# Kernel optimization log

Measured on AMD Instinct MI355X. Metric: run time of the kernel, lower is better.

Reference implementation:

```python
import math
import jax
import jax.numpy as jnp
from jax import lax
import numpy as np

D_MODEL = 1024
BATCH = 8
SEQ = 4096
DEPTH = 2

CTX_LEN = 256
GRID_W = 64
ROPE_BASE = 10000.0
F32 = jnp.float32
NEG_INF = -1e30
LN_EPS = 1e-6

HY_W = 256
HY_ORDER = 2
HY_DIRS = 2
HY_EMB = 33
HY_FFN = 64
HY_MIN_DECAY = math.log(1e-2) / 1.5
HY_MAX_DECAY = math.log(1e-2) / 0.3

SWA_HEADS = 4
SWA_KV = 2
SWA_HD = 64
SWA_WIN = 128
SWA_BLOCK = 128

RW_HEADS = 4
RW_HD = 64
RW_W = RW_HEADS * RW_HD
RW_DECAY_R = 64
RW_AAA_R = 64
RW_GATE_R = 128
RW_GN_EPS = 64e-5

DF_HEADS = 4
DF_HD = 32
DF_VD = 2 * DF_HD
DF_W = DF_HEADS * DF_VD
DF_BLOCK = 128

N_BRANCH = 4
BR_W = 256
D_FF = 2816
DN_ALPHA = (2 * DEPTH) ** 0.25
DN_BETA = (8 * DEPTH) ** -0.25

SWA_SIZES = (SWA_HEADS * SWA_HD, SWA_KV * SWA_HD, SWA_KV * SWA_HD)
RW_SIZES = (RW_W, RW_W, RW_W, RW_DECAY_R, RW_DECAY_R, RW_AAA_R, RW_GATE_R, RW_GATE_R)
DF_SIZES = (DF_W, DF_W, DF_W)
IN_SIZES = (3 * HY_W, sum(SWA_SIZES), sum(RW_SIZES), sum(DF_SIZES), N_BRANCH * D_MODEL)
IN_COLS = sum(IN_SIZES)


def split_at(t, sizes):
    return jnp.split(t, np.cumsum(sizes)[:-1].tolist(), axis=-1)


def layer_norm(x, g=None, b=None):
    xf = x.astype(F32)
    mu = jnp.mean(xf, -1, keepdims=True)
    var = jnp.mean(jnp.square(xf - mu), -1, keepdims=True)
    y = (xf - mu) * lax.rsqrt(var + LN_EPS)
    if g is not None:
        y = y * g + b
    return y.astype(x.dtype)


def modulate(x, shift, scale):
    return layer_norm(x) * (1 + scale) + shift


def dwconv3(x, w, b):
    xp = jnp.pad(x, ((0, 0), (1, 1), (0, 0)))
    return xp[:, :-2] * w[0] + x * w[1] + xp[:, 2:] * w[2] + b


def axial_rope(x):
    L, d = x.shape[1], x.shape[-1]
    rows = L // GRID_W
    row = jnp.repeat(jnp.arange(rows), GRID_W)
    col = jnp.tile(jnp.arange(GRID_W), rows)
    nf = d // 4
    inv = ROPE_BASE ** (-jnp.arange(nf, dtype=F32) / nf)
    bshape = (L,) + (1,) * (x.ndim - 3) + (nf,)
    xf = x.astype(F32)
    out = []
    for half, pos in enumerate((row, col)):
        ang = (pos.astype(F32)[:, None] * inv[None, :]).reshape(bshape)
        cos, sin = jnp.cos(ang), jnp.sin(ang)
        xh = xf[..., half * 2 * nf:(half + 1) * 2 * nf]
        x1, x2 = xh[..., :nf], xh[..., nf:]
        out += [x1 * cos - x2 * sin, x1 * sin + x2 * cos]
    return jnp.concatenate(out, -1).astype(x.dtype)


def sink_softmax(logit_list, sink_b):
    lead = logit_list[0].shape[:-1]
    z = jnp.concatenate([t.astype(F32) for t in logit_list]
                        + [jnp.broadcast_to(sink_b.astype(F32), lead + (1,))], -1)
    return jax.nn.softmax(z, -1)[..., :-1]


def hyena_spectrum(L, w1, b1, w2, b2, w3, freq):
    t = jnp.linspace(0.0, 1.0, L, dtype=F32)[:, None]
    bands = (HY_EMB - 1) // 2
    w = 2.0 * math.pi * jnp.arange(L, dtype=F32) / L
    fb = jnp.linspace(1e-4, bands - 1, bands, dtype=F32)
    ang = w[:, None] * fb[None, :]
    z = jnp.concatenate([t, jnp.cos(ang), -jnp.sin(ang)], -1)
    fr = freq.astype(F32)
    hdn = jnp.sin(fr * (z @ w1.astype(F32) + b1.astype(F32)))
    hdn = jnp.sin(fr * (hdn @ w2.astype(F32) + b2.astype(F32)))
    filt = (hdn @ w3.astype(F32)).reshape(L, HY_ORDER, HY_DIRS, HY_W)
    deltas = jnp.abs(jnp.linspace(HY_MIN_DECAY, HY_MAX_DECAY, HY_W, dtype=F32))
    filt = filt * jnp.exp(-t * deltas[None, :])[:, None, None, :]
    filt = filt / jnp.sum(jnp.abs(filt), axis=(0, 2), keepdims=True)
    fwd, bwd = filt[:, :, 0], filt[:, :, 1]
    kern = jnp.concatenate([fwd, jnp.zeros_like(fwd[:1]), bwd[:0:-1]], axis=0)
    return jnp.fft.rfft(kern, axis=0)


def fft_longconv(z, kf, bias):
    L = z.shape[1]
    zf = jnp.fft.rfft(z.astype(F32), n=2 * L, axis=1)
    y = jnp.fft.irfft(zf * kf[None], n=2 * L, axis=1)[:, :L]
    return (y + z * bias).astype(z.dtype)


def hyena_mix(p, conv_w, conv_b, kf, bias):
    v, x1, x2 = jnp.split(dwconv3(p, conv_w, conv_b), 3, -1)
    zz = x1 * fft_longconv(v, kf[:, 0], bias[0])
    return x2 * fft_longconv(zz, kf[:, 1], bias[1])


def hyena_branch(p, pc, need_ctx, conv_w, conv_b, fw1, fb1, fw2, fb2, fw3, ffreq, bias):
    kf = hyena_spectrum(p.shape[1], fw1, fb1, fw2, fb2, fw3, ffreq)
    y = hyena_mix(p, conv_w, conv_b, kf, bias)
    yc = None
    if need_ctx:
        kfc = hyena_spectrum(pc.shape[1], fw1, fb1, fw2, fb2, fw3, ffreq)
        yc = hyena_mix(pc, conv_w, conv_b, kfc, bias)
    return y, yc


def swa_latent(q, k, v, kc, vc, sink):
    B, L = q.shape[:2]
    nb = L // SWA_BLOCK
    G = SWA_HEADS // SWA_KV
    scale = SWA_HD ** -0.5
    qb = q.reshape(B, nb, SWA_BLOCK, SWA_KV, G, SWA_HD)

    def band(t):
        tp = jnp.pad(t, ((0, 0), (SWA_BLOCK, SWA_BLOCK), (0, 0), (0, 0)))
        tp = tp.reshape(B, nb + 2, SWA_BLOCK, SWA_KV, SWA_HD)
        return jnp.concatenate([tp[:, :-2], tp[:, 1:-1], tp[:, 2:]], axis=2)

    kb, vb = band(k), band(v)
    s_loc = jnp.einsum('bnqkgd,bnskd->bnkgqs', qb, kb).astype(F32) * scale
    s_ctx = jnp.einsum('bnqkgd,bckd->bnkgqc', qb, kc).astype(F32) * scale
    blk = jnp.arange(nb)[:, None, None]
    qpos = blk * SWA_BLOCK + jnp.arange(SWA_BLOCK)[None, :, None]
    kpos = (blk - 1) * SWA_BLOCK + jnp.arange(3 * SWA_BLOCK)[None, None, :]
    valid = (jnp.abs(kpos - qpos) <= SWA_WIN) & (kpos >= 0) & (kpos < L)
    s_loc = jnp.where(valid[None, :, None, None], s_loc, NEG_INF)
    p = sink_softmax([s_loc, s_ctx], sink.reshape(SWA_KV, G)[:, :, None, None])
    nl = 3 * SWA_BLOCK
    o = (jnp.einsum('bnkgqs,bnskd->bnqkgd', p[..., :nl].astype(v.dtype), vb)
         + jnp.einsum('bnkgqc,bckd->bnqkgd', p[..., nl:].astype(v.dtype), vc))
    return o.reshape(B, L, SWA_HEADS * SWA_HD)


def swa_context(qc, kc, vc, sink):
    B, C = qc.shape[:2]
    G = SWA_HEADS // SWA_KV
    qg = qc.reshape(B, C, SWA_KV, G, SWA_HD)
    s = jnp.einsum('bqkgd,bckd->bkgqc', qg, kc).astype(F32) * SWA_HD ** -0.5
    p = sink_softmax([s], sink.reshape(SWA_KV, G)[:, :, None, None])
    o = jnp.einsum('bkgqc,bckd->bqkgd', p.astype(vc.dtype), vc)
    return o.reshape(B, C, SWA_HEADS * SWA_HD)


def swa_branch(p, pc, need_ctx, sink):
    B, L = p.shape[:2]
    C = pc.shape[1]
    q, k, v = split_at(p, SWA_SIZES)
    qc, kc, vc = split_at(pc, SWA_SIZES)
    q = axial_rope(q.reshape(B, L, SWA_HEADS, SWA_HD))
    k = axial_rope(k.reshape(B, L, SWA_KV, SWA_HD))
    v = v.reshape(B, L, SWA_KV, SWA_HD)
    kc = kc.reshape(B, C, SWA_KV, SWA_HD)
    vc = vc.reshape(B, C, SWA_KV, SWA_HD)
    y = swa_latent(q, k, v, kc, vc, sink)
    yc = swa_context(qc.reshape(B, C, SWA_HEADS, SWA_HD), kc, vc, sink) if need_ctx else None
    return y, yc


def rwkv_streams(p, mu, w0, w2, a0, a2, g2, k_k, k_a):
    B, L = p.shape[:2]
    pp = jnp.pad(p, ((0, 0), (1, 1), (0, 0)))
    p = p + (0.5 * (pp[:, :-2] + pp[:, 2:]) - p) * mu
    r, k, v, wd_f, wd_b, ad, gd_f, gd_b = split_at(p, RW_SIZES)

    def heads(t):
        return t.reshape(B, L, RW_HEADS, RW_HD)

    def decay(wd, w0d, w2d):
        wlog = -jax.nn.softplus(-(w0d + jnp.tanh(wd) @ w2d)) - 0.5
        return jnp.exp(-jnp.exp(wlog.astype(F32)))

    a = jax.nn.sigmoid(a0 + ad @ a2)
    kk = heads(k * k_k).astype(F32)
    kk = kk / jnp.maximum(jnp.sqrt(jnp.sum(kk * kk, -1, keepdims=True)), 1e-12)
    k = k * (1 + (a - 1) * k_a)
    g_f = jax.nn.sigmoid(gd_f) @ g2[0]
    g_b = jax.nn.sigmoid(gd_b) @ g2[1]
    return (heads(r), heads(k), heads(v), kk, heads(a),
            heads(decay(wd_f, w0[0], w2[0])), heads(decay(wd_b, w0[1], w2[1])),
            heads(g_f), heads(g_b))


def rwkv_scan(state0, r, dec, k, v, kk, a, reverse, emit):
    xs = tuple(jnp.moveaxis(t.astype(F32), 1, 0) for t in (r, dec, k, v, kk, a))

    def step(S, inp):
        r_t, w_t, k_t, v_t, kk_t, a_t = inp
        sa = jnp.einsum('bhvk,bhk->bhv', S, -kk_t)
        S = (S * w_t[:, :, None, :] + sa[..., None] * (kk_t * a_t)[:, :, None, :]
             + v_t[..., None] * k_t[:, :, None, :])
        return S, (jnp.einsum('bhvk,bhk->bhv', S, r_t) if emit else None)

    S, out = lax.scan(step, state0, xs, reverse=reverse)
    return S, (jnp.moveaxis(out, 0, 1) if emit else None)


def rwkv_out(o_f, o_b, r, k, v, g_f, g_b, r_k, lnx_g, lnx_b):
    B, L = r.shape[:2]
    gam = lnx_g.reshape(RW_HEADS, RW_HD)
    bet = lnx_b.reshape(RW_HEADS, RW_HD)

    def gn(o):
        mu = jnp.mean(o, -1, keepdims=True)
        var = jnp.mean(jnp.square(o - mu), -1, keepdims=True)
        return (o - mu) * lax.rsqrt(var + RW_GN_EPS) * gam + bet

    bonus = jnp.sum(r * k * r_k, -1, keepdims=True) * v
    y = (gn(o_f) + bonus) * g_f + (gn(o_b) + bonus) * g_b
    return y.reshape(B, L, RW_W).astype(v.dtype)


def rwkv_branch(p, pc, need_ctx, mu, w0, w2, a0, a2, g2, k_k, k_a, r_k, lnx_g, lnx_b):
    r, k, v, kk, a, d_f, d_b, g_f, g_b = rwkv_streams(p, mu, w0, w2, a0, a2, g2, k_k, k_a)
    rc, kc, vc, kkc, ac, dc_f, dc_b, gc_f, gc_b = rwkv_streams(pc, mu, w0, w2, a0, a2, g2, k_k, k_a)
    S0 = jnp.zeros((p.shape[0], RW_HEADS, RW_HD, RW_HD), F32)
    Sf, oc_f = rwkv_scan(S0, rc, dc_f, kc, vc, kkc, ac, False, need_ctx)
    Sb, oc_b = rwkv_scan(S0, rc, dc_b, kc, vc, kkc, ac, True, need_ctx)
    _, o_f = rwkv_scan(Sf, r, d_f, k, v, kk, a, False, True)
# ... rest of the reference not shown
```

## Files before the change

### kernel.hip

```cpp
#include <hip/hip_runtime.h>
#include <hip/hip_cooperative_groups.h>
#include <cstdio>
#include <cstdint>
namespace cg = cooperative_groups;

#define DI __device__ __forceinline__
typedef unsigned short bf16_t;
typedef short bf16x8 __attribute__((ext_vector_type(8)));
typedef float f32x4 __attribute__((ext_vector_type(4)));

constexpr int D = 1024, NB = 8, SL = 4096, CL = 256;
constexpr int ML = NB * SL, MC = NB * CL, MT = ML + MC;
constexpr int KEYS = SL + CL;
constexpr int NTHR = 512;
constexpr float DN_ALPHA = 1.41421356237f;
constexpr size_t UNIT = (size_t)MT * 512;

constexpr size_t WB_IN = 0;
constexpr size_t WB_GATE = WB_IN + (size_t)3328 * 1024 * 2;
constexpr size_t WB_BR = WB_GATE + (size_t)4096 * 1024 * 2;
constexpr size_t WB_OUT = WB_BR + (size_t)4 * 1024 * 256 * 2;
constexpr size_t WB_UP = WB_OUT + (size_t)1024 * 1024 * 2;
constexpr size_t WB_DOWN = WB_UP + (size_t)5632 * 1024 * 2;
constexpr size_t WB_END = WB_DOWN + (size_t)1024 * 2816 * 2;
// ... 335 lines not shown
  uint4 o = make_uint4(0, 0, 0, 0);
  if (srccol0 >= 0) {
    o.x = pack2(T[(kc + 0) * 65 + n], T[(kc + 1) * 65 + n]);
    o.y = pack2(T[(kc + 2) * 65 + n], T[(kc + 3) * 65 + n]);
    o.z = pack2(T[(kc + 4) * 65 + n], T[(kc + 5) * 65 + n]);
    o.w = pack2(T[(kc + 6) * 65 + n], T[(kc + 7) * 65 + n]);
  }
  *(uint4*)(dst + (long)(n0 + nd) * K + k0 + kc) = o;
}

DI void ph_convert(const Params& p, int l, char* smem) {
  for (int u = blockIdx.x; u < 4508; u += gridDim.x) {
    if (u < 832) {
      int gI = u >> 4, kt = u & 15; int n0 = gI * 64; int sc;
      if (n0 < 1280) sc = n0; else if (n0 < 2048) sc = 2496 + (n0 - 1280); else if (n0 < 3264) sc = 1280 + (n0 - 2048); else sc = -1;
      cvt_unit(p.in[6] + (size_t)l * 1024 * 7360, 7360, sc, kt * 64, (bf16_t*)(p.ws + WB_IN), 1024, n0, smem);
    } else if (u < 1856) {
      int v = u - 832; int gI = v >> 4, kt = v & 15;
      cvt_unit(p.in[6] + (size_t)l * 1024 * 7360, 7360, 3264 + gI * 64, kt * 64, (bf16_t*)(p.ws + WB_GATE), 1024, gI * 64, smem);
    } else if (u < 2112) {
      int v = u - 1856; int gI = v >> 2, kt = v & 3; int j = gI >> 4, gg = gI & 15;
      cvt_unit(p.in[33] + ((size_t)l * 4 + j) * 256 * 1024, 1024, gg * 64, kt * 64, (bf16_t*)(p.ws + WB_BR) + (size_t)j * 1024 * 256, 256, gg * 64, smem);
    } else if (u < 2368) {
      int v = u - 2112; int gI = v >> 4, kt = v & 15;
      cvt_unit(p.in[34] + (size_t)l * 1024 * 1024, 1024, gI * 64, kt * 64, (bf16_t*)(p.ws + WB_OUT), 1024, gI * 64, smem);
    } else if (u < 3776) {
      int v = u - 2368; int gI = v >> 4, kt = v & 15; int nt = gI >> 2, q = gI & 3;
      cvt_unit(p.in[37] + (size_t)l * 1024 * 5632, 5632, (q >> 1) * 2816 + nt * 128 + (q & 1) * 64, kt * 64, (bf16_t*)(p.ws + WB_UP), 1024, gI * 64, smem);
    } else if (u < 4480) {
      int v = u - 3776; int gI = v / 44, kt = v % 44;
      cvt_unit(p.in[40] + (size_t)l * 2816 * 1024, 1024, gI * 64, kt * 64, (bf16_t*)(p.ws + WB_DOWN), 2816, gI * 64, smem);
    } else {
      int v = u - 4480;
      if (v < 4) cvt_unit(p.in[19] + (size_t)l * 2 * 64 * 256, 256, v * 64, 0, (bf16_t*)(p.ws + RWW_F), 64, v * 64, smem, false);
      else if (v < 8) cvt_unit(p.in[19] + (size_t)l * 2 * 64 * 256 + 64 * 256, 256, (v - 4) * 64, 0, (bf16_t*)(p.ws + RWW_B), 64, (v - 4) * 64, smem, false);
      else if (v < 12) cvt_unit(p.in[21] + (size_t)l * 64 * 256, 256, (v - 8) * 64, 0, (bf16_t*)(p.ws + RWW_A), 64, (v - 8) * 64, smem, false);
      else if (v < 20) { int w = v - 12; cvt_unit(p.in[22] + (size_t)l * 2 * 128 * 256, 256, (w >> 1) * 64, (w & 1) * 64, (bf16_t*)(p.ws + RWW_GF), 128, (w >> 1) * 64, smem, false); }
      else { int w = v - 20; cvt_unit(p.in[22] + (size_t)l * 2 * 128 * 256 + 128 * 256, 256, (w >> 1) * 64, (w & 1) * 64, (bf16_t*)(p.ws + RWW_GB), 128, (w >> 1) * 64, smem, false); }
    }
  }
}

DI void ph_ada(const Params& p, char* smem) {
  float* S = (float*)smem;
  float* R = S + 9 * 1024;
  const int tid = my_tid();
  bool loaded = false;
  for (int u = blockIdx.x; u < 192; u += gridDim.x) {
    if (!loaded) {
      __syncthreads();
      for (int i = tid; i < 9 * 1024; i += NTHR) { float c = i < 8192 ? p.in[1][i] : p.in[3][i - 8192]; S[i] = siluf_(c); }
      loaded = true;
    }
    __syncthreads();
    int l = u / 96, n0 = (u % 96) * 64;
    int col = tid & 63, ks = tid >> 6;
    const float* W = p.in[4] + (size_t)l * 1024 * 6144 + n0 + col;
    float a[9];
#pragma unroll
    for (int b = 0; b < 9; ++b) a[b] = 0.f;
    for (int k = ks * 128; k < ks * 128 + 128; ++k) {
      float w = W[(size_t)k * 6144];
#pragma unroll
      for (int b = 0; b < 9; ++b) a[b] += S[b * 1024 + k] * w;
    }
#pragma unroll
    for (int b = 0; b < 9; ++b) R[(ks * 9 + b) * 64 + col] = a[b];
    __syncthreads();
    for (int i = tid; i < 9 * 64; i += NTHR) {
      int b = i >> 6, c = i & 63; float s = 0.f;
#pragma unroll
// ... 47 lines not shown
      H1[tt * 64 + f] = sinf(fr[f] * s);
    }
    __syncthreads();
    for (int i = tid; i < 16 * 64; i += NTHR) {
      int tt = i >> 6, f = i & 63; float s = b2[f];
      for (int k = 0; k < 64; ++k) s += H1[tt * 64 + k] * W2[k * 64 + f];
      H2[tt * 64 + f] = sinf(fr[f] * s);
    }
    __syncthreads();
    float a0[16], a1[16];
#pragma unroll
    for (int i = 0; i < 16; ++i) { a0[i] = 0.f; a1[i] = 0.f; }
    for (int k = 0; k < 64; ++k) {
      float wa = w3[k * 1024 + tid], wb = w3[k * 1024 + 512 + tid];
#pragma unroll
      for (int i = 0; i < 16; ++i) { float h = H2[i * 64 + k]; a0[i] += h * wa; a1[i] += h * wb; }
    }
    {
      int w = tid & 255;
      float delta = fabsf(-3.0701134573253944f + (-15.350567286626972f + 3.0701134573253944f) * (float)w / 255.f);
#pragma unroll
      for (int i = 0; i < 16; ++i) {
        float tn = (float)(t0 + i) / (float)(Lf - 1);
        float dec = expf(-tn * delta);
        dst[(size_t)(t0 + i) * 1024 + tid] = a0[i] * dec;
        dst[(size_t)(t0 + i) * 1024 + 512 + tid] = a1[i] * dec;
      }
    }
  }
}

DI float2 cmul(float2 a, float2 b) { return make_float2(a.x * b.x - a.y * b.y, a.x * b.y + a.y * b.x); }
DI float2 cmulc(float2 a, float2 b) { return make_float2(a.x * b.x + a.y * b.y, a.y * b.x - a.x * b.y); }
DI void fft_dif(float2* X, const float2* W) {
  const int tid = my_tid();
  for (int ls = 12; ls >= 0; --ls) {
    const int span = 1 << ls;
    __syncthreads();
#pragma unroll
    for (int i = 0; i < 8; ++i) {
      int bf = tid + i * 512; int pos = bf & (span - 1); int i0 = ((bf >> ls) << (ls + 1)) + pos; int i1 = i0 + span;
      float2 a = X[i0], b = X[i1]; float2 w = W[span - 1 + pos];
      X[i0] = make_float2(a.x + b.x, a.y + b.y);
      X[i1] = cmul(make_float2(a.x - b.x, a.y - b.y), w);
    }
  }
  __syncthreads();
}
DI void fft_dit_inv(float2* X, const float2* W) {
  const int tid = my_tid();
  for (int ls = 0; ls <= 12; ++ls) {
    const int span = 1 << ls;
    __syncthreads();
#pragma unroll
    for (int i = 0; i < 8; ++i) {
      int bf = tid + i * 512; int pos = bf & (span - 1); int i0 = ((bf >> ls) << (ls + 1)) + pos; int i1 = i0 + span;
      float2 a = X[i0], b = X[i1]; float2 w = W[span - 1 + pos];
      float2 t = cmulc(b, w);
      X[i0] = make_float2(a.x + t.x, a.y + t.y);
      X[i1] = make_float2(a.x - t.x, a.y - t.y);
    }
  }
  __syncthreads();
}
DI void load_twiddles(const Params& p, float2* W) {
  const float2* tw = (const float2*)(p.ws + MISC_TW);
  for (int i = my_tid(); i < 8191; i += NTHR) {
    const int ls = 31 - __clz(i + 1); const int pos = i + 1 - (1 << ls);
    W[i] = tw[pos << (12 - ls)];
  }
}

DI void ph_kf(const Params& p, int l, char* smem) {
  float2* X = (float2*)smem; float2* W = X + 8192; float* red = (float*)(W + 8192);
  const int tid = my_tid(), lane = tid & 63, wid = tid >> 6;
  const float* rawf = (const float*)(p.ws + R_RAWF);
  float2* kf = (float2*)(p.ws + OFF_KF);
  bool tw = false;
  for (int u = blockIdx.x; u < 256; u += gridDim.x) {
    if (!tw) { load_twiddles(p, W); tw = true; }
    const int o = u >> 7, c = (u & 127) * 2;
    float2 fw[8], bw[8]; float sa = 0.f, sb = 0.f;
#pragma unroll
    for (int i = 0; i < 8; ++i) {
      int t = tid + i * 512;
      fw[i] = *(const float2*)(rawf + (size_t)t * 1024 + o * 512 + c);
      bw[i] = *(const float2*)(rawf + (size_t)t * 1024 + o * 512 + 256 + c);
      sa += fabsf(fw[i].x) + fabsf(bw[i].x); sb += fabsf(fw[i].y) + fabsf(bw[i].y);
    }
    sa = wave_sum(sa); sb = wave_sum(sb);
    __syncthreads();
    if (lane == 0) { red[wid * 2] = sa; red[wid * 2 + 1] = sb; }
    __syncthreads();
// ... 82 lines not shown
    if (ag) {
      float* dst = row < ML ? dst_lat + (size_t)row * D : dst_ctx + (size_t)(row - ML) * D;
#pragma unroll
      for (int i = 0; i < 4; ++i) {
        float4 gg = *(const float4*)(ag + i * 256 + lane * 4), bb = *(const float4*)(ab + i * 256 + lane * 4);
        v[i].x = v[i].x * gg.x + bb.x; v[i].y = v[i].y * gg.y + bb.y; v[i].z = v[i].z * gg.z + bb.z; v[i].w = v[i].w * gg.w + bb.w;
        *(float4*)(dst + i * 256 + lane * 4) = v[i];
      }
      if (U) {
        s = 0.f;
#pragma unroll
        for (int i = 0; i < 4; ++i) s += v[i].x + v[i].y + v[i].z + v[i].w;
        mu = wave_sum(s) * (1.f / 1024.f); q = 0.f;
#pragma unroll
        for (int i = 0; i < 4; ++i) { v[i].x -= mu; v[i].y -= mu; v[i].z -= mu; v[i].w -= mu; q += v[i].x * v[i].x + v[i].y * v[i].y + v[i].z * v[i].z + v[i].w * v[i].w; }
        rs = rsqrtf(wave_sum(q) * (1.f / 1024.f) + 1e-6f);
#pragma unroll
        for (int i = 0; i < 4; ++i) { v[i].x *= rs; v[i].y *= rs; v[i].z *= rs; v[i].w *= rs; }
      }
    }
    if (U) {
      const float* m = mod + (size_t)mod_idx(row) * 6144 + sh_off;
#pragma unroll
      for (int i = 0; i < 4; ++i) {
        float4 sh = *(const float4*)(m + i * 256 + lane * 4), sc = *(const float4*)(m + 1024 + i * 256 + lane * 4);
        uint2 o; o.x = pack2(v[i].x * (1.f + sc.x) + sh.x, v[i].y * (1.f + sc.y) + sh.y);
        o.y = pack2(v[i].z * (1.f + sc.z) + sh.z, v[i].w * (1.f + sc.w) + sh.w);
        *(uint2*)(U + (size_t)row * D + i * 256 + lane * 4) = o;
      }
    }
  }
}

DI void ph_inproj(const Params& p, char* smem) {
  const bf16_t* U = (const bf16_t*)(p.ws + R_U);
  const bf16_t* Bt = (const bf16_t*)(p.ws + WB_IN);
  const int lane = my_tid() & 63, wid = my_tid() >> 6, wm = wid >> 2, wn = wid & 3, g = lane >> 4, r16 = lane & 15;
  for (int it = 0;; ++it) {
    int mtile, ntile;
    if (!next_tile(it, 136, 13, mtile, ntile)) break;
    f32x4 acc[8][4]; zero_acc256(acc);
    gemm_glds256(acc, U, 1024, (long)mtile * 256, Bt + (size_t)ntile * 256 * 1024, 1024, 1024, smem);
    int b, key0;
    if (mtile < 128) { b = mtile >> 4; key0 = (mtile & 15) * 256; } else { b = mtile - 128; key0 = SL; }
    const int wc0 = ntile * 256 + wn * 64;
    bf16_t* tbase = nullptr; int tcols = 0, tcol0 = 0;
    if (wc0 < 768) { tbase = (bf16_t*)(p.ws + R_PHY); tcols = 768; tcol0 = wc0; }
    else if (wc0 >= 1152 && wc0 < 1280) { tbase = (bf16_t*)(p.ws + R_VTSW); tcols = 128; tcol0 = wc0 - 1152; }
    else if (wc0 >= 1792 && wc0 < 2048) { tbase = (bf16_t*)(p.ws + R_VTDF); tcols = 256; tcol0 = wc0 - 1792; }
    if (tbase) {
#pragma unroll
      for (int mt = 0; mt < 8; ++mt)
#pragma unroll
        for (int nt = 0; nt < 4; ++nt) {
          int col = tcol0 + r16 * 4 + nt;
          int key = key0 + wm * 128 + mt * 16 + g * 4;
          uint2 o; o.x = pack2(acc[mt][nt][0], acc[mt][nt][1]); o.y = pack2(acc[mt][nt][2], acc[mt][nt][3]);
          *(uint2*)(tbase + ((size_t)b * tcols + col) * KEYS + key) = o;
        }
    } else if (wc0 < 3264) {
      bf16_t* rb; int ld, c0;
      if (wc0 < 1152) { rb = (bf16_t*)(p.ws + R_PSW); ld = 384; c0 = wc0 - 768; }
      else if (wc0 < 1792) { rb = (bf16_t*)(p.ws + R_PDF); ld = 512; c0 = wc0 - 1280; }
      else { rb = (bf16_t*)(p.ws + R_PRW); ld = 1216; c0 = wc0 - 2048; }
      const int col = c0 + r16 * 4;
#pragma unroll
      for (int mt = 0; mt < 8; ++mt)
#pragma unroll
// ... 147 lines not shown
      int base = hd * 64 + half * 32; float2 cs = T16[(half ? pc : pr) * 16 + f];
      float x1 = bf2f(q[base + f]), x2 = bf2f(q[base + 16 + f]);
      q[base + f] = (bf16_t)f2bf(x1 * cs.x - x2 * cs.y); q[base + 16 + f] = (bf16_t)f2bf(x1 * cs.y + x2 * cs.x);
    }
    bf16_t* d = Pdf + (size_t)row * 512;
#pragma unroll
    for (int i = 0; i < 4; ++i) {
      int pi = lane + i * 64; int gi = pi >> 4, pp = pi & 15; int half = pp >> 3, f = pp & 7;
      int base = gi * 32 + half * 16; float2 cs = T8[(half ? pc : pr) * 8 + f];
      float x1 = bf2f(d[base + f]), x2 = bf2f(d[base + 8 + f]);
      d[base + f] = (bf16_t)f2bf(x1 * cs.x - x2 * cs.y); d[base + 8 + f] = (bf16_t)f2bf(x1 * cs.y + x2 * cs.x);
    }
  }
}

DI float rw_shift(const bf16_t* __restrict__ P, int row, int t, int len, int col, float mu) {
  float c = bf2f(P[(size_t)row * 1216 + col]);
  float a = t >= 1 ? bf2f(P[(size_t)(row - 1) * 1216 + col]) : 0.f;
  float b = t + 1 < len ? bf2f(P[(size_t)(row + 1) * 1216 + col]) : 0.f;
  return c + (0.5f * (a + b) - c) * mu;
}
DI void ph_rwprep(const Params& p, int l, char* smem) {
  constexpr int AST = 912, RST = 1552, ROFF = 32 * AST;
  const int tid = my_tid(), lane = tid & 63, wid = tid >> 6, g = lane >> 4, r16 = lane & 15;
  const int tg = wid >> 2, hd = wid & 3;
  const bf16_t* P = (const bf16_t*)(p.ws + R_PRW);
  const float* mu = p.in[17] + (size_t)l * 1216;
  const float* w0 = p.in[18] + (size_t)l * 512; const float* a0 = p.in[20] + (size_t)l * 256;
  const float* kkw = p.in[23] + (size_t)l * 256; const float* kaw = p.in[24] + (size_t)l * 256;
  bf16_t* S = (bf16_t*)(p.ws + R_STR); bf16_t* Gs = (bf16_t*)(p.ws + R_G);
  const size_t SU = (size_t)MT * 256;
  float w0f[4], w0b[4], a0c[4], kkc[4], kac[4];
#pragma unroll
  for (int nt = 0; nt < 4; ++nt) { int c = hd * 64 + nt * 16 + r16; w0f[nt] = w0[c]; w0b[nt] = w0[256 + c]; a0c[nt] = a0[c]; kkc[nt] = kkw[c]; kac[nt] = kaw[c]; }
  for (int u = blockIdx.x; u < MT / 32; u += gridDim.x) {
    const int row0 = u * 32; int t0, len;
    if (row0 < ML) { t0 = row0 & (SL - 1); len = SL; } else { t0 = (row0 - ML) & (CL - 1); len = CL; }
    __syncthreads();
    for (int item = tid; item < 32 * 152; item += NTHR) {
      const int tk = item / 152, c8 = item - tk * 152; const int row = row0 + tk, t = t0 + tk;
      const uint4 uc = *(const uint4*)(P + (size_t)row * 1216 + c8 * 8);
      uint4 ua = make_uint4(0, 0, 0, 0), ub = make_uint4(0, 0, 0, 0);
      if (t >= 1) ua = *(const uint4*)(P + (size_t)(row - 1) * 1216 + c8 * 8);
      if (t + 1 < len) ub = *(const uint4*)(P + (size_t)(row + 1) * 1216 + c8 * 8);
      const float4 m0 = *(const float4*)(mu + c8 * 8), m1 = *(const float4*)(mu + c8 * 8 + 4);
      float o[8];
      {
        const unsigned wc[4] = {uc.x, uc.y, uc.z, uc.w}, wa[4] = {ua.x, ua.y, ua.z, ua.w}, wb[4] = {ub.x, ub.y, ub.z, ub.w};
        const float mm[8] = {m0.x, m0.y, m0.z, m0.w, m1.x, m1.y, m1.z, m1.w};
#pragma unroll
        for (int i = 0; i < 4; ++i) {
          float c_lo = bflo(wc[i]), c_hi = bfhi(wc[i]);
          o[2 * i] = c_lo + (0.5f * (bflo(wa[i]) + bflo(wb[i])) - c_lo) * mm[2 * i];
          o[2 * i + 1] = c_hi + (0.5f * (bfhi(wa[i]) + bfhi(wb[i])) - c_hi) * mm[2 * i + 1];
        }
      }
      char* dst;
      if (c8 < 96) dst = smem + ROFF + tk * RST + c8 * 16;
      else {
        const int cc = c8 * 8 - 768;
        if (cc < 128) {
#pragma unroll
          for (int i = 0; i < 8; ++i) o[i] = tanhf(o[i]);
        } else if (cc >= 192) {
#pragma unroll
          for (int i = 0; i < 8; ++i) o[i] = sigmoidf_(o[i]);
        }
        dst = smem + tk * AST + cc * 2;
      }
      uint4 ov; ov.x = pack2(o[0], o[1]); ov.y = pack2(o[2], o[3]); ov.z = pack2(o[4], o[5]); ov.w = pack2(o[6], o[7]);
      *(uint4*)dst = ov;
    }
    __syncthreads();
    f32x4 acc[5][4];
#pragma unroll
    for (int o5 = 0; o5 < 5; ++o5)
#pragma unroll
      for (int nt = 0; nt < 4; ++nt) acc[o5][nt] = (f32x4){0.f, 0.f, 0.f, 0.f};
    const char* Arow = smem + (tg * 16 + r16) * AST + g * 16;
#pragma unroll
    for (int o5 = 0; o5 < 5; ++o5) {
      const int kbase = o5 < 3 ? o5 * 64 : (o5 == 3 ? 192 : 320);
      const int KK = o5 < 3 ? 64 : 128;
      const bf16_t* Wt = (const bf16_t*)(p.ws + (o5 == 0 ? RWW_F : o5 == 1 ? RWW_B : o5 == 2 ? RWW_A : o5 == 3 ? RWW_GF : RWW_GB));
#pragma unroll
      for (int ks = 0; ks < KK / 32; ++ks) {
        const bf16x8 af = *(const bf16x8*)(Arow + (kbase + ks * 32) * 2);
#pragma unroll
        for (int nt = 0; nt < 4; ++nt) {
          const bf16x8 bf = *(const bf16x8*)(Wt + (size_t)(hd * 64 + nt * 16 + r16) * KK + ks * 32 + g * 8);
          acc[o5][nt] = __builtin_amdgcn_mfma_f32_16x16x32_bf16(af, bf, acc[o5][nt], 0, 0, 0);
        }
        if (ks & 1) asm volatile("" ::: "memory");
      }
    }
#pragma unroll
    for (int j = 0; j < 4; ++j) {
      const int tk = tg * 16 + g * 4 + j; const size_t row = (size_t)row0 + tk;
      const char* rk = smem + ROFF + tk * RST;
      float kv[4], n2 = 0.f;
#pragma unroll
      for (int nt = 0; nt < 4; ++nt) { int c = hd * 64 + nt * 16 + r16; kv[nt] = bf2f(*(const unsigned short*)(rk + (256 + c) * 2)); float q = kv[nt] * kkc[nt]; n2 += q * q; }
      n2 = sum16(n2);
      const float inv = 1.f / fmaxf(sqrtf(n2), 1e-12f);
#pragma unroll
      for (int nt = 0; nt < 4; ++nt) {
        const int c = hd * 64 + nt * 16 + r16;
        const float r = bf2f(*(const unsigned short*)(rk + c * 2)), v = bf2f(*(const unsigned short*)(rk + (512 + c) * 2)), k = kv[nt];
        const float a = sigmoidf_(a0c[nt] + acc[2][nt][j]);
        const float kk = k * kkc[nt] * inv;
        const float kp = k * (1.f + (a - 1.f) * kac[nt]);
        const float bq = kk * a;
        const float xf = -(w0f[nt] + acc[0][nt][j]); const float spf = fmaxf(xf, 0.f) + log1pf(__expf(-fabsf(xf)));
        const float xb = -(w0b[nt] + acc[1][nt][j]); const float spb = fmaxf(xb, 0.f) + log1pf(__expf(-fabsf(xb)));
        const float ef = __expf(-spf - 0.5f), eb = __expf(-spb - 0.5f);
        const float d_f = -expm1f(-ef), d_b = -expm1f(-eb);
        const size_t o = row * 256 + c;
        S[o] = (bf16_t)f2bf(r); S[SU + o] = (bf16_t)f2bf(kp); S[2 * SU + o] = (bf16_t)f2bf(v); S[3 * SU + o] = (bf16_t)f2bf(kk);
        S[4 * SU + o] = (bf16_t)f2bf(bq); S[5 * SU + o] = (bf16_t)f2bf(d_f); S[6 * SU + o] = (bf16_t)f2bf(d_b);
        Gs[o] = (bf16_t)f2bf(acc[3][nt][j]); Gs[SU + o] = (bf16_t)f2bf(acc[4][nt][j]);
      }
    }
  }
}

DI long scan_row(int b, int dir, int s) {
  if (s < CL) return (long)ML + b * CL + (dir ? (CL - 1 - s) : s);
  int t = s - CL; return (long)b * SL + (dir ? (SL - 1 - t) : t);
}
DI float sum8(float v) {
  v += dpp_mov<0xB1>(v);
  v += dpp_mov<0x4E>(v);
  v += dpp_mov<0x141>(v);
  return v;
}
DI void ph_scan(const Params& p, char* smem) {
  const int tid = my_tid(), lane = tid & 63, wid = tid >> 6;
  const bf16_t* S = (const bf16_t*)(p.ws + R_STR);
  const size_t SU = (size_t)MT * 256;
  constexpr int T = 32, NSTEP = CL + SL, NCH = NSTEP / T;
  typedef float f32x2 __attribute__((ext_vector_type(2)));
  for (int u = blockIdx.x; u < 128; u += gridDim.x) {
    const int chain = u >> 1, rg = u & 1; const int dir = chain & 1, bh = chain >> 1, b = bh >> 2, h = bh & 3;
    bf16_t* O = (bf16_t*)(p.ws + (dir ? R_OB : R_OF));
    uint4 q0, q1, q2;
    auto SC_GLOAD = [&](int ci) {
#pragma unroll
      for (int j = 0; j < 3; ++j) {
        int idx = tid + j * 512; int st = idx >> 8, s = (idx & 255) >> 3, ck = idx & 7;
        long row = scan_row(b, dir, ci * T + s);
        int sid = st < 5 ? st : 5 + dir;
        uint4 v = *(const uint4*)(S + sid * SU + row * 256 + h * 64 + ck * 8);
        if (j == 0) q0 = v; else if (j == 1) q1 = v; else q2 = v;
      }
// ... 263 lines not shown
  const float4 bet = *(const float4*)(p.in[27] + (size_t)l * 256 + lane * 4);
  const int nrows = (l == 0) ? MT : ML;
  for (int row = blockIdx.x * 8 + wid; row < nrows; row += gridDim.x * 8) {
    const size_t o = (size_t)row * 256 + lane * 4;
    uint2 ur = *(const uint2*)(S + o), uk = *(const uint2*)(S + SU + o), uv = *(const uint2*)(S + 2 * SU + o);
    uint2 uf = *(const uint2*)(OF + o), ub = *(const uint2*)(OB + o), ugf = *(const uint2*)(Gs + o), ugb = *(const uint2*)(Gs + SU + o);
    float r[4] = {bflo(ur.x), bfhi(ur.x), bflo(ur.y), bfhi(ur.y)};
    float k[4] = {bflo(uk.x), bfhi(uk.x), bflo(uk.y), bfhi(uk.y)};
    float v[4] = {bflo(uv.x), bfhi(uv.x), bflo(uv.y), bfhi(uv.y)};
    float f[4] = {bflo(uf.x), bfhi(uf.x), bflo(uf.y), bfhi(uf.y)};
    float bb[4] = {bflo(ub.x), bfhi(ub.x), bflo(ub.y), bfhi(ub.y)};
    float gf[4] = {bflo(ugf.x), bfhi(ugf.x), bflo(ugf.y), bfhi(ugf.y)};
    float gb[4] = {bflo(ugb.x), bfhi(ugb.x), bflo(ugb.y), bfhi(ugb.y)};
    const float rkv[4] = {rk.x, rk.y, rk.z, rk.w}; const float ga[4] = {gam.x, gam.y, gam.z, gam.w}; const float be[4] = {bet.x, bet.y, bet.z, bet.w};
    float bon = 0.f, sf = 0.f, sb = 0.f;
#pragma unroll
    for (int i = 0; i < 4; ++i) { bon += r[i] * k[i] * rkv[i]; sf += f[i]; sb += bb[i]; }
    bon = sum16(bon); float muf = sum16(sf) * (1.f / 64.f), mub = sum16(sb) * (1.f / 64.f);
    float qf = 0.f, qb = 0.f;
#pragma unroll
    for (int i = 0; i < 4; ++i) { f[i] -= muf; bb[i] -= mub; qf += f[i] * f[i]; qb += bb[i] * bb[i]; }
    float rsf = rsqrtf(sum16(qf) * (1.f / 64.f) + 64e-5f), rsb = rsqrtf(sum16(qb) * (1.f / 64.f) + 64e-5f);
    float y[4];
#pragma unroll
    for (int i = 0; i < 4; ++i) {
      float bn = bon * v[i];
      y[i] = (f[i] * rsf * ga[i] + be[i] + bn) * gf[i] + (bb[i] * rsb * ga[i] + be[i] + bn) * gb[i];
    }
    uint2 oo; oo.x = pack2(y[0], y[1]); oo.y = pack2(y[2], y[3]);
    *(uint2*)(Y + o) = oo;
  }
}

DI void ph_merge(const Params& p, int l, char* smem) {
  const bf16_t* U = (const bf16_t*)(p.ws + R_URE);
  const int lane = my_tid() & 63, wid = my_tid() >> 6, wm = wid >> 1, wn = wid & 1, g = lane >> 4, r16 = lane & 15;
  const int mtiles = (l == 0) ? 136 : 128;
  bf16_t* ACC = (bf16_t*)(p.ws + R_ACC);
  for (int it = 0;; ++it) {
    int mtile, ntile;
    if (!next_tile(it, mtiles, 8, mtile, ntile)) break;
    uint2 accS[4][4];
#pragma unroll
    for (int mt = 0; mt < 4; ++mt)
#pragma unroll
      for (int nt = 0; nt < 4; ++nt) accS[mt][nt] = make_uint2(0u, 0u);
    for (int j = 0; j < 4; ++j) {
      uint2 pb[4][4];
      {
        f32x4 accB[4][4]; zero_acc<4>(accB);
        const size_t yoff = (j == 0) ? R_YHY : (j == 1) ? R_YSW : (j == 2) ? R_YRW : R_YDF;
        gemm_glds(accB, (const bf16_t*)(p.ws + yoff), 256, RowPlain{(long)mtile * 256}, (const bf16_t*)(p.ws + WB_BR) + ((size_t)j * 1024 + ntile * 128) * 256, 256, 256, smem, (const bf16_t*)(p.ws + MISC_ZERO));
#pragma unroll
        for (int mt = 0; mt < 4; ++mt)
#pragma unroll
          for (int nt = 0; nt < 4; ++nt) { pb[mt][nt].x = pack2(accB[mt][nt][0], accB[mt][nt][1]); pb[mt][nt].y = pack2(accB[mt][nt][2], accB[mt][nt][3]); }
      }
      f32x4 accG[4][4]; zero_acc<4>(accG);
      gemm_glds(accG, U, 1024, RowPlain{(long)mtile * 256}, (const bf16_t*)(p.ws + WB_GATE) + ((size_t)j * 1024 + ntile * 128) * 1024, 1024, 1024, smem, (const bf16_t*)(p.ws + MISC_ZERO));
#pragma unroll
      for (int mt = 0; mt < 4; ++mt)
#pragma unroll
        for (int nt = 0; nt < 4; ++nt) {
          float v0 = bflo(accS[mt][nt].x) + sigmoidf_(accG[mt][nt][0]) * bflo(pb[mt][nt].x);
          float v1 = bfhi(accS[mt][nt].x) + sigmoidf_(accG[mt][nt][1]) * bfhi(pb[mt][nt].x);
          float v2 = bflo(accS[mt][nt].y) + sigmoidf_(accG[mt][nt][2]) * bflo(pb[mt][nt].y);
          float v3 = bfhi(accS[mt][nt].y) + sigmoidf_(accG[mt][nt][3]) * bfhi(pb[mt][nt].y);
          accS[mt][nt].x = pack2(v0, v1); accS[mt][nt].y = pack2(v2, v3);
// ... 108 lines not shown
#ifndef REP_ATTN
#define REP_ATTN 1
#endif
#ifndef PH_END
#define PH_END 24
#endif
DI void grid_barrier(unsigned* bar, unsigned& epoch) {
  __syncthreads();
  epoch += 1;
  if (my_tid() == 0) {
    __threadfence();
    const unsigned target = epoch * gridDim.x;
    __hip_atomic_fetch_add(bar, 1u, __ATOMIC_RELAXED, __HIP_MEMORY_SCOPE_AGENT);
    while (__hip_atomic_load(bar, __ATOMIC_RELAXED, __HIP_MEMORY_SCOPE_AGENT) < target) __builtin_amdgcn_s_sleep(1);
    __threadfence();
  }
  __syncthreads();
}
#define SYNC_OR_RET(idx) do { if ((idx) + 1 >= PH_END) return; if ((idx) == 0) grid.sync(); else grid_barrier((unsigned*)(p.ws + MISC_BAR), epoch); } while (0)
template <int l>
DI void run_layer(const Params& p, cg::grid_group& grid, char* smem, unsigned& epoch) {
  const float* mod = (const float*)(p.ws + MISC_MOD) + (size_t)l * 9 * 6144;
  float* hc = (float*)(p.ws + OFF_HC);
  const float* hl_src = (l == 0) ? p.in[0] : p.out;
  const float* hc_src = (l == 0) ? p.in[2] : hc;
  constexpr int B0 = l * 12;
  if (l == 0) {
    ph_convert(p, 0, smem);
    ph_ada(p, smem);
    hy_rawfilter(p, 0, SL, (float*)(p.ws + R_RAWF), smem);
    hy_rawfilter(p, 0, CL, (float*)(p.ws + MISC_RAWC), smem);
    SYNC_OR_RET(B0 + 0);
    ph_kf(p, 0, smem);
    ph_ln(hl_src, hc_src, nullptr, nullptr, nullptr, nullptr, (bf16_t*)(p.ws + R_U), mod, 0, MT);
    SYNC_OR_RET(B0 + 1);
  }
  for (int rep = 0; rep < REP_GEMM; ++rep) ph_inproj(p, smem);
  SYNC_OR_RET(B0 + 2);
  for (int rep = 0; rep < REP_HY; ++rep) {
  if (blockIdx.x == 0 && my_tid() == 0) *(unsigned*)(p.ws + MISC_BAR + 64 + 64 * l) = 0u;
  ph_hyena(p, l, smem);
  if (l == 0) ph_hyena_ctx(p, l, smem);
  }
  ph_rope(p, smem);
  for (int rep = 0; rep < REP_RWP; ++rep) ph_rwprep(p, l, smem);
  SYNC_OR_RET(B0 + 3);
  for (int rep = 0; rep < REP_SCAN; ++rep) ph_scan(p, smem);
  for (int rep = 0; rep < REP_ATTN; ++rep) ph_attn(p, l, smem);
  SYNC_OR_RET(B0 + 4);
  ph_rwout(p, l);
  ph_ln(hl_src, hc_src, nullptr, nullptr, nullptr, nullptr, (bf16_t*)(p.ws + R_URE), mod, 0, l == 0 ? MT : ML);
  SYNC_OR_RET(B0 + 5);
  for (int rep = 0; rep < REP_GEMM; ++rep) ph_merge(p, l, smem);
  SYNC_OR_RET(B0 + 6);
  ph_resgemm(p, l, (const bf16_t*)(p.ws + R_ACC), 1024, (const bf16_t*)(p.ws + WB_OUT), hl_src, hc_src, 2048, smem);
  if (l == 0) hy_rawfilter(p, 1, SL, (float*)(p.ws + R_RAWF), smem);
  SYNC_OR_RET(B0 + 7);
  ph_ln(p.out, hc, p.out, hc, p.in[35] + (size_t)l * D, p.in[36] + (size_t)l * D, (bf16_t*)(p.ws + R_U), mod, 3072, l == 0 ? MT : ML);
  if (l == 0) ph_kf(p, 1, smem);
  SYNC_OR_RET(B0 + 8);
  for (int rep = 0; rep < REP_GEMM; ++rep) ph_ffnup(p, l, smem);
  SYNC_OR_RET(B0 + 9);
  ph_resgemm(p, l, (const bf16_t*)(p.ws + R_HID), 2816, (const bf16_t*)(p.ws + WB_DOWN), p.out, hc, 5120, smem);
  SYNC_OR_RET(B0 + 10);
  if (l == 0) {
    ph_ln(p.out, hc, p.out, hc, p.in[41], p.in[42], (bf16_t*)(p.ws + R_U), mod + 9 * 6144, 0, MT);
    ph_convert(p, 1, smem);
  } else {
    ph_ln(p.out, hc, p.out, hc, p.in[41] + (size_t)l * D, p.in[42] + (size_t)l * D, nullptr, mod, 0, ML);
  }
  SYNC_OR_RET(B0 + 11);
}

__global__ void __launch_bounds__(NTHR) mega(Params p) {
  extern __shared__ __attribute__((aligned(16))) char smem[];
  cg::grid_group grid = cg::this_grid();
  unsigned epoch = 0;
  if (blockIdx.x == 0 && my_tid() == 0) *(unsigned*)(p.ws + MISC_BAR) = 0u;
  if (blockIdx.x == 0 && my_tid() < 64) *(unsigned*)(p.ws + MISC_ZERO + my_tid() * 4) = 0u;
  run_layer<0>(p, grid, smem, epoch);
  if (PH_END > 12) run_layer<1>(p, grid, smem, epoch);
}

extern "C" void kernel_launch(void* const* d_in, const int* in_sizes, int n_in, void* d_out, int out_size,
                              void* d_ws, size_t ws_size, hipStream_t stream) {
  static int grid_blocks = 0;
// ... 18 lines not shown
```

Measured before the change: 8.055 ms.

## Use radix-4 FFT stages, vectorize RWKV prep stores, reuse layer-0 modulated input

Replaces the radix-2 shared-memory FFT passes with radix-4 passes plus a final radix-2 pass using float4. This halves the number of barrier-separated stages and loads each element fewer times. The RWKV prep phase now gives each lane 4 contiguous channels, so shared reads and global bf16 stores become 8-byte vector accesses. In layer 0 the modulated LayerNorm input is written once into the output buffer and reused by both the input projection and the merge, which drops a second LayerNorm pass; the weight conversion calls also lose a trailing false argument, so they switch to the default mode.

```diff
diff --git a/kernel.hip b/kernel.hip
--- a/kernel.hip
+++ b/kernel.hip
@@ -391,11 +391,11 @@
       cvt_unit(p.in[40] + (size_t)l * 2816 * 1024, 1024, gI * 64, kt * 64, (bf16_t*)(p.ws + WB_DOWN), 2816, gI * 64, smem);
     } else {
       int v = u - 4480;
-      if (v < 4) cvt_unit(p.in[19] + (size_t)l * 2 * 64 * 256, 256, v * 64, 0, (bf16_t*)(p.ws + RWW_F), 64, v * 64, smem, false);
-      else if (v < 8) cvt_unit(p.in[19] + (size_t)l * 2 * 64 * 256 + 64 * 256, 256, (v - 4) * 64, 0, (bf16_t*)(p.ws + RWW_B), 64, (v - 4) * 64, smem, false);
-      else if (v < 12) cvt_unit(p.in[21] + (size_t)l * 64 * 256, 256, (v - 8) * 64, 0, (bf16_t*)(p.ws + RWW_A), 64, (v - 8) * 64, smem, false);
-      else if (v < 20) { int w = v - 12; cvt_unit(p.in[22] + (size_t)l * 2 * 128 * 256, 256, (w >> 1) * 64, (w & 1) * 64, (bf16_t*)(p.ws + RWW_GF), 128, (w >> 1) * 64, smem, false); }
-      else { int w = v - 20; cvt_unit(p.in[22] + (size_t)l * 2 * 128 * 256 + 128 * 256, 256, (w >> 1) * 64, (w & 1) * 64, (bf16_t*)(p.ws + RWW_GB), 128, (w >> 1) * 64, smem, false); }
+      if (v < 4) cvt_unit(p.in[19] + (size_t)l * 2 * 64 * 256, 256, v * 64, 0, (bf16_t*)(p.ws + RWW_F), 64, v * 64, smem);
+      else if (v < 8) cvt_unit(p.in[19] + (size_t)l * 2 * 64 * 256 + 64 * 256, 256, (v - 4) * 64, 0, (bf16_t*)(p.ws + RWW_B), 64, (v - 4) * 64, smem);
+      else if (v < 12) cvt_unit(p.in[21] + (size_t)l * 64 * 256, 256, (v - 8) * 64, 0, (bf16_t*)(p.ws + RWW_A), 64, (v - 8) * 64, smem);
+      else if (v < 20) { int w = v - 12; cvt_unit(p.in[22] + (size_t)l * 2 * 128 * 256, 256, (w >> 1) * 64, (w & 1) * 64, (bf16_t*)(p.ws + RWW_GF), 128, (w >> 1) * 64, smem); }
+      else { int w = v - 20; cvt_unit(p.in[22] + (size_t)l * 2 * 128 * 256 + 128 * 256, 256, (w >> 1) * 64, (w & 1) * 64, (bf16_t*)(p.ws + RWW_GB), 128, (w >> 1) * 64, smem); }
     }
   }
 }
@@ -509,33 +509,57 @@
 
 DI float2 cmul(float2 a, float2 b) { return make_float2(a.x * b.x - a.y * b.y, a.x * b.y + a.y * b.x); }
 DI float2 cmulc(float2 a, float2 b) { return make_float2(a.x * b.x + a.y * b.y, a.y * b.x - a.x * b.y); }
+DI float2 cadd(float2 a, float2 b) { return make_float2(a.x + b.x, a.y + b.y); }
+DI float2 csub(float2 a, float2 b) { return make_float2(a.x - b.x, a.y - b.y); }
 DI void fft_dif(float2* X, const float2* W) {
   const int tid = my_tid();
-  for (int ls = 12; ls >= 0; --ls) {
-    const int span = 1 << ls;
-    __syncthreads();
-#pragma unroll
-    for (int i = 0; i < 8; ++i) {
-      int bf = tid + i * 512; int pos = bf & (span - 1); int i0 = ((bf >> ls) << (ls + 1)) + pos; int i1 = i0 + span;
-      float2 a = X[i0], b = X[i1]; float2 w = W[span - 1 + pos];
-      X[i0] = make_float2(a.x + b.x, a.y + b.y);
-      X[i1] = cmul(make_float2(a.x - b.x, a.y - b.y), w);
-    }
+  for (int ls = 12; ls >= 2; ls -= 2) {
+    const int s = 1 << ls, h = s >> 1;
+    __syncthreads();
+#pragma unroll
+    for (int i = 0; i < 4; ++i) {
+      const int bf = tid + i * 512; const int j = bf & (h - 1); const int base = ((bf >> (ls - 1)) << (ls + 1)) + j;
+      const float2 x0 = X[base], x1 = X[base + h], x2 = X[base + s], x3 = X[base + s + h];
+      const float2 w1 = W[s - 1 + j], w2 = W[h - 1 + j];
+      const float2 y0 = cadd(x0, x2), y2 = cmul(csub(x0, x2), w1), y1 = cadd(x1, x3);
+      const float2 t = cmul(csub(x1, x3), w1); const float2 y3 = make_float2(t.y, -t.x);
+      X[base] = cadd(y0, y1); X[base + h] = cmul(csub(y0, y1), w2);
+      X[base + s] = cadd(y2, y3); X[base + s + h] = cmul(csub(y2, y3), w2);
+    }
+  }
+  __syncthreads();
+#pragma unroll
+  for (int i = 0; i < 4; ++i) {
+    const int q = tid + i * 512;
+    float4 a = *(float4*)(X + 4 * q), b = *(float4*)(X + 4 * q + 2);
+    *(float4*)(X + 4 * q) = make_float4(a.x + a.z, a.y + a.w, a.x - a.z, a.y - a.w);
+    *(float4*)(X + 4 * q + 2) = make_float4(b.x + b.z, b.y + b.w, b.x - b.z, b.y - b.w);
   }
   __syncthreads();
 }
 DI void fft_dit_inv(float2* X, const float2* W) {
   const int tid = my_tid();
-  for (int ls = 0; ls <= 12; ++ls) {
-    const int span = 1 << ls;
-    __syncthreads();
-#pragma unroll
-    for (int i = 0; i < 8; ++i) {
-      int bf = tid + i * 512; int pos = bf & (span - 1); int i0 = ((bf >> ls) << (ls + 1)) + pos; int i1 = i0 + span;
-      float2 a = X[i0], b = X[i1]; float2 w = W[span - 1 + pos];
-      float2 t = cmulc(b, w);
-      X[i0] = make_float2(a.x + t.x, a.y + t.y);
-      X[i1] = make_float2(a.x - t.x, a.y - t.y);
+  __syncthreads();
+#pragma unroll
+  for (int i = 0; i < 4; ++i) {
+    const int q = tid + i * 512;
+    float4 a = *(float4*)(X + 4 * q), b = *(float4*)(X + 4 * q + 2);
+    *(float4*)(X + 4 * q) = make_float4(a.x + a.z, a.y + a.w, a.x - a.z, a.y - a.w);
+    *(float4*)(X + 4 * q + 2) = make_float4(b.x + b.z, b.y + b.w, b.x - b.z, b.y - b.w);
+  }
+  for (int ls = 2; ls <= 12; ls += 2) {
+    const int s = 1 << ls, h = s >> 1;
+    __syncthreads();
+#pragma unroll
+    for (int i = 0; i < 4; ++i) {
+      const int bf = tid + i * 512; const int j = bf & (h - 1); const int base = ((bf >> (ls - 1)) << (ls + 1)) + j;
+      const float2 e0 = X[base], e1 = X[base + h], e2 = X[base + s], e3 = X[base + s + h];
+      const float2 w1 = W[s - 1 + j], w2 = W[h - 1 + j];
+      const float2 t1 = cmulc(e1, w2), t3 = cmulc(e3, w2);
+      const float2 u0 = cadd(e0, t1), u1 = csub(e0, t1), u2 = cadd(e2, t3), u3 = csub(e2, t3);
+      const float2 a2 = cmulc(u2, w1); const float2 q3 = cmulc(u3, w1); const float2 a3 = make_float2(-q3.y, q3.x);
+      X[base] = cadd(u0, a2); X[base + s] = csub(u0, a2);
+      X[base + h] = cadd(u1, a3); X[base + s + h] = csub(u1, a3);
     }
   }
   __syncthreads();
@@ -684,8 +708,7 @@
   }
 }
 
-DI void ph_inproj(const Params& p, char* smem) {
-  const bf16_t* U = (const bf16_t*)(p.ws + R_U);
+DI void ph_inproj(const Params& p, const bf16_t* U, char* smem) {
   const bf16_t* Bt = (const bf16_t*)(p.ws + WB_IN);
   const int lane = my_tid() & 63, wid = my_tid() >> 6, wm = wid >> 2, wn = wid & 3, g = lane >> 4, r16 = lane & 15;
   for (int it = 0;; ++it) {
@@ -899,7 +922,7 @@
   const size_t SU = (size_t)MT * 256;
   float w0f[4], w0b[4], a0c[4], kkc[4], kac[4];
 #pragma unroll
-  for (int nt = 0; nt < 4; ++nt) { int c = hd * 64 + nt * 16 + r16; w0f[nt] = w0[c]; w0b[nt] = w0[256 + c]; a0c[nt] = a0[c]; kkc[nt] = kkw[c]; kac[nt] = kaw[c]; }
+  for (int nt = 0; nt < 4; ++nt) { int c = hd * 64 + r16 * 4 + nt; w0f[nt] = w0[c]; w0b[nt] = w0[256 + c]; a0c[nt] = a0[c]; kkc[nt] = kkw[c]; kac[nt] = kaw[c]; }
   for (int u = blockIdx.x; u < MT / 32; u += gridDim.x) {
     const int row0 = u * 32; int t0, len;
     if (row0 < ML) { t0 = row0 & (SL - 1); len = SL; } else { t0 = (row0 - ML) & (CL - 1); len = CL; }
@@ -965,28 +988,40 @@
     for (int j = 0; j < 4; ++j) {
       const int tk = tg * 16 + g * 4 + j; const size_t row = (size_t)row0 + tk;
       const char* rk = smem + ROFF + tk * RST;
-      float kv[4], n2 = 0.f;
-#pragma unroll
-      for (int nt = 0; nt < 4; ++nt) { int c = hd * 64 + nt * 16 + r16; kv[nt] = bf2f(*(const unsigned short*)(rk + (256 + c) * 2)); float q = kv[nt] * kkc[nt]; n2 += q * q; }
+      const int c0 = hd * 64 + r16 * 4;
+      const uint2 ur = *(const uint2*)(rk + c0 * 2), uk = *(const uint2*)(rk + (256 + c0) * 2), uv = *(const uint2*)(rk + (512 + c0) * 2);
+      const float rv[4] = {bflo(ur.x), bfhi(ur.x), bflo(ur.y), bfhi(ur.y)};
+      const float kv[4] = {bflo(uk.x), bfhi(uk.x), bflo(uk.y), bfhi(uk.y)};
+      const float vv[4] = {bflo(uv.x), bfhi(uv.x), bflo(uv.y), bfhi(uv.y)};
+      float n2 = 0.f;
+#pragma unroll
+      for (int nt = 0; nt < 4; ++nt) { float q = kv[nt] * kkc[nt]; n2 += q * q; }
       n2 = sum16(n2);
       const float inv = 1.f / fmaxf(sqrtf(n2), 1e-12f);
+      float o_kp[4], o_kk[4], o_b[4], o_df[4], o_db[4];
 #pragma unroll
       for (int nt = 0; nt < 4; ++nt) {
-        const int c = hd * 64 + nt * 16 + r16;
-        const float r = bf2f(*(const unsigned short*)(rk + c * 2)), v = bf2f(*(const unsigned short*)(rk + (512 + c) * 2)), k = kv[nt];
+        const float k = kv[nt];
         const float a = sigmoidf_(a0c[nt] + acc[2][nt][j]);
         const float kk = k * kkc[nt] * inv;
-        const float kp = k * (1.f + (a - 1.f) * kac[nt]);
-        const float bq = kk * a;
+        o_kp[nt] = k * (1.f + (a - 1.f) * kac[nt]);
+        o_kk[nt] = kk; o_b[nt] = kk * a;
         const float xf = -(w0f[nt] + acc[0][nt][j]); const float spf = fmaxf(xf, 0.f) + log1pf(__expf(-fabsf(xf)));
         const float xb = -(w0b[nt] + acc[1][nt][j]); const float spb = fmaxf(xb, 0.f) + log1pf(__expf(-fabsf(xb)));
         const float ef = __expf(-spf - 0.5f), eb = __expf(-spb - 0.5f);
-        const float d_f = -expm1f(-ef), d_b = -expm1f(-eb);
-        const size_t o = row * 256 + c;
-        S[o] = (bf16_t)f2bf(r); S[SU + o] = (bf16_t)f2bf(kp); S[2 * SU + o] = (bf16_t)f2bf(v); S[3 * SU + o] = (bf16_t)f2bf(kk);
-        S[4 * SU + o] = (bf16_t)f2bf(bq); S[5 * SU + o] = (bf16_t)f2bf(d_f); S[6 * SU + o] = (bf16_t)f2bf(d_b);
-        Gs[o] = (bf16_t)f2bf(acc[3][nt][j]); Gs[SU + o] = (bf16_t)f2bf(acc[4][nt][j]);
-      }
+        o_df[nt] = -expm1f(-ef); o_db[nt] = -expm1f(-eb);
+      }
+      const size_t o = row * 256 + c0;
+      uint2 w;
+      w.x = pack2(rv[0], rv[1]); w.y = pack2(rv[2], rv[3]); *(uint2*)(S + o) = w;
+      w.x = pack2(o_kp[0], o_kp[1]); w.y = pack2(o_kp[2], o_kp[3]); *(uint2*)(S + SU + o) = w;
+      w.x = pack2(vv[0], vv[1]); w.y = pack2(vv[2], vv[3]); *(uint2*)(S + 2 * SU + o) = w;
+      w.x = pack2(o_kk[0], o_kk[1]); w.y = pack2(o_kk[2], o_kk[3]); *(uint2*)(S + 3 * SU + o) = w;
+      w.x = pack2(o_b[0], o_b[1]); w.y = pack2(o_b[2], o_b[3]); *(uint2*)(S + 4 * SU + o) = w;
+      w.x = pack2(o_df[0], o_df[1]); w.y = pack2(o_df[2], o_df[3]); *(uint2*)(S + 5 * SU + o) = w;
+      w.x = pack2(o_db[0], o_db[1]); w.y = pack2(o_db[2], o_db[3]); *(uint2*)(S + 6 * SU + o) = w;
+      w.x = pack2(acc[3][0][j], acc[3][1][j]); w.y = pack2(acc[3][2][j], acc[3][3][j]); *(uint2*)(Gs + o) = w;
+      w.x = pack2(acc[4][0][j], acc[4][1][j]); w.y = pack2(acc[4][2][j], acc[4][3][j]); *(uint2*)(Gs + SU + o) = w;
     }
   }
 }
@@ -1316,8 +1351,7 @@
   }
 }
 
-DI void ph_merge(const Params& p, int l, char* smem) {
-  const bf16_t* U = (const bf16_t*)(p.ws + R_URE);
+DI void ph_merge(const Params& p, int l, const bf16_t* U, char* smem) {
   const int lane = my_tid() & 63, wid = my_tid() >> 6, wm = wid >> 1, wn = wid & 1, g = lane >> 4, r16 = lane & 15;
   const int mtiles = (l == 0) ? 136 : 128;
   bf16_t* ACC = (bf16_t*)(p.ws + R_ACC);
@@ -1492,10 +1526,10 @@
     hy_rawfilter(p, 0, CL, (float*)(p.ws + MISC_RAWC), smem);
     SYNC_OR_RET(B0 + 0);
     ph_kf(p, 0, smem);
-    ph_ln(hl_src, hc_src, nullptr, nullptr, nullptr, nullptr, (bf16_t*)(p.ws + R_U), mod, 0, MT);
+    ph_ln(hl_src, hc_src, nullptr, nullptr, nullptr, nullptr, (bf16_t*)p.out, mod, 0, MT);
     SYNC_OR_RET(B0 + 1);
   }
-  for (int rep = 0; rep < REP_GEMM; ++rep) ph_inproj(p, smem);
+  for (int rep = 0; rep < REP_GEMM; ++rep) ph_inproj(p, l == 0 ? (const bf16_t*)p.out : (const bf16_t*)(p.ws + R_U), smem);
   SYNC_OR_RET(B0 + 2);
   for (int rep = 0; rep < REP_HY; ++rep) {
   if (blockIdx.x == 0 && my_tid() == 0) *(unsigned*)(p.ws + MISC_BAR + 64 + 64 * l) = 0u;
@@ -1509,9 +1543,9 @@
   for (int rep = 0; rep < REP_ATTN; ++rep) ph_attn(p, l, smem);
   SYNC_OR_RET(B0 + 4);
   ph_rwout(p, l);
-  ph_ln(hl_src, hc_src, nullptr, nullptr, nullptr, nullptr, (bf16_t*)(p.ws + R_URE), mod, 0, l == 0 ? MT : ML);
+  if (l != 0) ph_ln(hl_src, hc_src, nullptr, nullptr, nullptr, nullptr, (bf16_t*)(p.ws + R_URE), mod, 0, ML);
   SYNC_OR_RET(B0 + 5);
-  for (int rep = 0; rep < REP_GEMM; ++rep) ph_merge(p, l, smem);
+  for (int rep = 0; rep < REP_GEMM; ++rep) ph_merge(p, l, l == 0 ? (const bf16_t*)p.out : (const bf16_t*)(p.ws + R_URE), smem);
   SYNC_OR_RET(B0 + 6);
   ph_resgemm(p, l, (const bf16_t*)(p.ws + R_ACC), 1024, (const bf16_t*)(p.ws + WB_OUT), hl_src, hc_src, 2048, smem);
   if (l == 0) hy_rawfilter(p, 1, SL, (float*)(p.ws + R_RAWF), smem);
```

Result: faster. 7.857 ms (-2.5%).
